# Optimization experiments

Hardware: AMD Instinct MI355X
Metric: run time of the kernel (lower is better)

## Reference

```python
"""One inference step of a single-layer hybrid decoder: parallel RetNet retention and GLA
branches merged by per-channel sigmoid gates, then a gated ConvFFN channel mixer.

Inputs:
  x_prompt   (BATCH, SEQ, D_MODEL)          new prompt sequences, positions 0..SEQ-1
  x_sample   (DEC_BATCH, DEC_SEQ, D_MODEL)  new tokens at positions PAST_LEN..PAST_LEN+DEC_SEQ-1
  state_ret  (DEPTH, DEC_BATCH, RET_HEADS, RET_DK, RET_DV)  retention recurrent state
  state_gla  (DEPTH, DEC_BATCH, GLA_HEADS, GLA_DK, GLA_DV)  GLA recurrent state
  cache_conv (DEPTH, DEC_BATCH, CONV_WIDTH-1, D_FF)         last up-projected rows of the ConvFFN
  followed by the weights (leading DEPTH axis) and the final norm gain.

Outputs (tuple):
  y_prompt          (BATCH, SEQ, D_MODEL)
  y_sample          (DEC_BATCH, DEC_SEQ, D_MODEL)
  ret_state_prompt  (DEPTH, BATCH, RET_HEADS, RET_DK, RET_DV)
  ret_state_sample  (DEPTH, DEC_BATCH, RET_HEADS, RET_DK, RET_DV)
  gla_state_prompt  (DEPTH, BATCH, GLA_HEADS, GLA_DK, GLA_DV)
  gla_state_sample  (DEPTH, DEC_BATCH, GLA_HEADS, GLA_DK, GLA_DV)
  conv_prompt       (DEPTH, BATCH, CONV_WIDTH-1, D_FF)
  conv_sample       (DEPTH, DEC_BATCH, CONV_WIDTH-1, D_FF)
"""
import jax, jax.numpy as jnp
from jax import lax

D_MODEL = 1024
BATCH = 8
SEQ = 2048
DEPTH = 1
DEC_BATCH = 128
DEC_SEQ = 4
PAST_LEN = 16384

RET_HEADS = 4
RET_DK = 128
RET_DV = 128
GLA_HEADS = 4
GLA_DK = 64
GLA_DV = 128
GLA_GATE_RANK = 16
GLA_GATE_TAU = 16.0
D_FF = 2816
CONV_WIDTH = 3
CHUNK = 64
ROPE_BASE = 10000.0
EPS = 1e-6

SPLIT_SIZES = (RET_HEADS * RET_DK, RET_HEADS * RET_DK, RET_HEADS * RET_DV, RET_HEADS * RET_DV,
               GLA_HEADS * GLA_DK, GLA_HEADS * GLA_DK, GLA_HEADS * GLA_DV, GLA_HEADS * GLA_DV,
               GLA_GATE_RANK, D_MODEL, D_MODEL)
D_IN = (2 * RET_HEADS * RET_DK + 2 * RET_HEADS * RET_DV + 2 * GLA_HEADS * GLA_DK
        + 2 * GLA_HEADS * GLA_DV + GLA_GATE_RANK + 2 * D_MODEL)


def rmsnorm(x, g):
    xf = x.astype(jnp.float32)
    y = xf * lax.rsqrt(jnp.mean(xf * xf, axis=-1, keepdims=True) + EPS)
    return (y * g.astype(jnp.float32)).astype(x.dtype)


def group_rmsnorm(o, g):
    B, L, H, dv = o.shape
    of = o.astype(jnp.float32)
    y = of * lax.rsqrt(jnp.mean(of * of, axis=-1, keepdims=True) + EPS)
    y = y.reshape(B, L, H * dv) * g.astype(jnp.float32)
    return y.astype(o.dtype)


def rotary(t, pos):
    half = t.shape[-1] // 2
    inv = ROPE_BASE ** (-jnp.arange(half, dtype=jnp.float32) / half)
    ang = pos[:, None] * inv[None, :]
    cos = jnp.cos(ang)[None, :, None, :]
    sin = jnp.sin(ang)[None, :, None, :]
    tf = t.astype(jnp.float32)
    t1, t2 = tf[..., :half], tf[..., half:]
    out = jnp.concatenate([t1 * cos - t2 * sin, t1 * sin + t2 * cos], axis=-1)
    return out.astype(t.dtype)


def chunked_gated_linear(q, k, v, log_a, s0):
    '''Per-token causal recurrence S_t = diag(a_t) S_{t-1} + k_t^T v_t, o_t = q_t S_t,
    evaluated in chunks. q,k,log_a: (B,L,H,dk); v: (B,L,H,dv); s0: (B,H,dk,dv).'''
    B, L, H, dk = q.shape
    dv = v.shape[-1]
    C = CHUNK if L % CHUNK == 0 else L
    n = L // C

    def to_chunks(t):
        return t.astype(jnp.float32).reshape(B, n, C, H, t.shape[-1]).transpose(1, 0, 3, 2, 4)

    qc, kc, vc, ac = to_chunks(q), to_chunks(k), to_chunks(v), to_chunks(log_a)
    mask = jnp.tril(jnp.ones((C, C), dtype=bool))

    def step(S, inp):
        qi, ki, vi, ai = inp
        b = jnp.cumsum(ai, axis=2)
        b_last = b[:, :, -1:, :]
        q_dec = qi * jnp.exp(b)
        k_dec = ki * jnp.exp(-b)
        scores = jnp.einsum('bhid,bhjd->bhij', q_dec, k_dec)
        scores = jnp.where(mask, scores, 0.0)
        o = (jnp.einsum('bhij,bhjv->bhiv', scores, vi)
             + jnp.einsum('bhid,bhdv->bhiv', q_dec, S))
        k_tail = ki * jnp.exp(b_last - b)
        S_new = (jnp.exp(b_last[:, :, 0, :])[..., None] * S
                 + jnp.einsum('bhjd,bhjv->bhdv', k_tail, vi))
        return S_new, o

    S, o = lax.scan(step, s0.astype(jnp.float32), (qc, kc, vc, ac))
    o = o.transpose(1, 0, 3, 2, 4).reshape(B, L, H, dv)
    return o.astype(v.dtype), S.astype(s0.dtype)


def causal_dwconv(u, prev, w, b):
    L = u.shape[1]
    ext = jnp.concatenate([prev.astype(u.dtype), u], axis=1)
    out = b + ext[:, 0:L] * w[0]
    for i in range(1, CONV_WIDTH):
        out = out + ext[:, i:i + L] * w[i]
    return out, ext[:, -(CONV_WIDTH - 1):]


def split_cols(p):
    outs, start = [], 0
    for s in SPLIT_SIZES:
        outs.append(p[..., start:start + s])
        start += s
    return outs


def layer(x, pos, s_ret, s_gla, conv_prev, ln1, w_in, w_gate_up, b_gate_up, g_ret, g_gla,
          w_ret_out, w_gla_out, w_o, ln2, w_up, conv_w, conv_b, w_down):
    B, L, _ = x.shape
    n = rmsnorm(x, ln1)
    proj = n @ w_in
    rq, rk, rv, rg, gq, gk, gv, gg, ga, m_r, m_g = split_cols(proj)

    rq = rotary(rq.reshape(B, L, RET_HEADS, RET_DK), pos)
    rk = rotary(rk.reshape(B, L, RET_HEADS, RET_DK), pos) * (RET_DK ** -0.5)
    rv = rv.reshape(B, L, RET_HEADS, RET_DV)
    log_gamma = jnp.log(1.0 - 2.0 ** (-5.0 - jnp.arange(RET_HEADS, dtype=jnp.float32)))
    log_g = jnp.broadcast_to(log_gamma[None, None, :, None], (B, L, RET_HEADS, RET_DK))
    o_r, s_ret_new = chunked_gated_linear(rq, rk, rv, log_g, s_ret)
    y_r = (group_rmsnorm(o_r, g_ret) * jax.nn.silu(rg)) @ w_ret_out

    z = (ga @ w_gate_up + b_gate_up).astype(jnp.float32)
    log_a = (jax.nn.log_sigmoid(z) / GLA_GATE_TAU).reshape(B, L, GLA_HEADS, GLA_DK)
    gq = gq.reshape(B, L, GLA_HEADS, GLA_DK) * (GLA_DK ** -0.5)
    gk = gk.reshape(B, L, GLA_HEADS, GLA_DK)
    gv = gv.reshape(B, L, GLA_HEADS, GLA_DV)
    o_g, s_gla_new = chunked_gated_linear(gq, gk, gv, log_a, s_gla)
    y_g = (group_rmsnorm(o_g, g_gla) * jax.nn.silu(gg)) @ w_gla_out

    mix = jax.nn.sigmoid(m_r) * y_r + jax.nn.sigmoid(m_g) * y_g
    h = x + mix @ w_o

    n2 = rmsnorm(h, ln2)
    up = n2 @ w_up
    u, vv = up[..., :D_FF], up[..., D_FF:]
    uc, conv_tail = causal_dwconv(u, conv_prev, conv_w, conv_b)
    h = h + (jax.nn.gelu(uc, approximate=False) * vv) @ w_down
    return h, s_ret_new, s_gla_new, conv_tail


def setup_inputs(seed: int = 0) -> dict:
    key = jax.random.key(seed)
    ks = jax.random.split(key, 24)
    f32 = jnp.float32

    def nrm(k, shape, scale):
        return jax.random.normal(k, shape, f32) * scale

    def gain(k, shape):
        return 1.0 + 0.02 * jax.random.normal(k, shape, f32)

    return {
        'x_prompt': nrm(ks[0], (BATCH, SEQ, D_MODEL), 1.0),
        'x_sample': nrm(ks[1], (DEC_BATCH, DEC_SEQ, D_MODEL), 1.0),
        'state_ret': nrm(ks[2], (DEPTH, DEC_BATCH, RET_HEADS, RET_DK, RET_DV), 0.3),
        'state_gla': nrm(ks[3], (DEPTH, DEC_BATCH, GLA_HEADS, GLA_DK, GLA_DV), 0.3),
        'cache_conv': nrm(ks[4], (DEPTH, DEC_BATCH, CONV_WIDTH - 1, D_FF), 1.0),
        'ln1': gain(ks[5], (DEPTH, D_MODEL)),
        'w_in': nrm(ks[6], (DEPTH, D_MODEL, D_IN), D_MODEL ** -0.5),
        'w_gate_up': nrm(ks[7], (DEPTH, GLA_GATE_RANK, GLA_HEADS * GLA_DK), GLA_GATE_RANK ** -0.5),
        'b_gate_up': nrm(ks[8], (DEPTH, GLA_HEADS * GLA_DK), 0.1),
        'g_ret': gain(ks[9], (DEPTH, RET_HEADS * RET_DV)),
        'g_gla': gain(ks[10], (DEPTH, GLA_HEADS * GLA_DV)),
        'w_ret_out': nrm(ks[11], (DEPTH, RET_HEADS * RET_DV, D_MODEL), (RET_HEADS * RET_DV) ** -0.5),
        'w_gla_out': nrm(ks[12], (DEPTH, GLA_HEADS * GLA_DV, D_MODEL), (GLA_HEADS * GLA_DV) ** -0.5),
        'w_o': nrm(ks[13], (DEPTH, D_MODEL, D_MODEL), D_MODEL ** -0.5),
        'ln2': gain(ks[14], (DEPTH, D_MODEL)),
        'w_up': nrm(ks[15], (DEPTH, D_MODEL, 2 * D_FF), D_MODEL ** -0.5),
        'conv_w': nrm(ks[16], (DEPTH, CONV_WIDTH, D_FF), CONV_WIDTH ** -0.5),
        'conv_b': nrm(ks[17], (DEPTH, D_FF), 0.02),
        'w_down': nrm(ks[18], (DEPTH, D_FF, D_MODEL), D_FF ** -0.5),
        'ln_f': gain(ks[19], (D_MODEL,)),
    }


def reference(x_prompt, x_sample, state_ret, state_gla, cache_conv, ln1, w_in, w_gate_up,
              b_gate_up, g_ret, g_gla, w_ret_out, w_gla_out, w_o, ln2, w_up, conv_w, conv_b,
              w_down, ln_f):
    Bp, Lp, _ = x_prompt.shape
    Ls = x_sample.shape[1]
    dt = x_prompt.dtype
    pos_p = jnp.arange(Lp, dtype=jnp.float32)
    pos_s = PAST_LEN + jnp.arange(Ls, dtype=jnp.float32)

    hp, hs = x_prompt, x_sample
    rp, rs, gp, gs, cp, cs = [], [], [], [], [], []
    for l in range(DEPTH):
        wl = (ln1[l], w_in[l], w_gate_up[l], b_gate_up[l], g_ret[l], g_gla[l], w_ret_out[l],
              w_gla_out[l], w_o[l], ln2[l], w_up[l], conv_w[l], conv_b[l], w_down[l])
        zr = jnp.zeros((Bp, RET_HEADS, RET_DK, RET_DV), dt)
        zg = jnp.zeros((Bp, GLA_HEADS, GLA_DK, GLA_DV), dt)
        zc = jnp.zeros((Bp, CONV_WIDTH - 1, D_FF), dt)
        hp, sr_p, sg_p, cv_p = layer(hp, pos_p, zr, zg, zc, *wl)
        hs, sr_s, sg_s, cv_s = layer(hs, pos_s, state_ret[l], state_gla[l], cache_conv[l], *wl)
        rp.append(sr_p); rs.append(sr_s)
        gp.append(sg_p); gs.append(sg_s)
        cp.append(cv_p); cs.append(cv_s)

    y_prompt = rmsnorm(hp, ln_f)
    y_sample = rmsnorm(hs, ln_f)
    return (y_prompt, y_sample, jnp.stack(rp), jnp.stack(rs), jnp.stack(gp), jnp.stack(gs),
            jnp.stack(cp), jnp.stack(cs))
```

## Files before the change

kernel.hip:

```cpp
#include <hip/hip_runtime.h>
#include <hip/hip_cooperative_groups.h>
#include <cstdio>
namespace cg = cooperative_groups;

#define LAS __attribute__((address_space(3)))
#define DI __device__ __forceinline__
typedef unsigned short bf16_t;
typedef short bf16x8 __attribute__((ext_vector_type(8)));
typedef short s16x4 __attribute__((ext_vector_type(4)));
typedef float f32x4 __attribute__((ext_vector_type(4)));
typedef float f32x2 __attribute__((ext_vector_type(2)));
typedef float f32x16 __attribute__((ext_vector_type(16)));
typedef unsigned u32x4 __attribute__((ext_vector_type(4)));
typedef unsigned u32x2 __attribute__((ext_vector_type(2)));
typedef __bf16 bf16x2_t __attribute__((ext_vector_type(2)));

constexpr int T_TOK = 16896, TP = 16384, DM = 1024, DIN = 5648, NPROJ = 5632, DFF = 2816, NUP = 5632;
constexpr float EPS = 1e-6f;
constexpr size_t OUT_Y = 0, OUT_RSP = 17301504, OUT_RSS = OUT_RSP + 524288, OUT_GSP = OUT_RSS + 8388608, OUT_GSS = OUT_GSP + 262144,
                 OUT_CP = OUT_GSS + 4194304, OUT_CS = OUT_CP + 45056, OUT_END = OUT_CS + 720896;
constexpr size_t WS_WIN = 0, WS_WMIX = WS_WIN + (size_t)NPROJ * DM * 2, WS_WO = WS_WMIX + (size_t)DM * DM * 2, WS_WUP = WS_WO + (size_t)DM * DM * 2,
                 WS_WDN = WS_WUP + (size_t)NUP * DM * 2, WS_PROJ = WS_WDN + (size_t)DM * DFF * 2;
constexpr size_t SEG512 = (size_t)T_TOK * 512 * 2, SEG256 = (size_t)T_TOK * 256 * 2, SEG1024 = (size_t)T_TOK * 1024 * 2;
constexpr size_t PQ_R = WS_PROJ, PK_R = PQ_R + SEG512, PV_R = PK_R + SEG512, PG_R = PV_R + SEG512, PQ_G = PG_R + SEG512, PK_G = PQ_G + SEG256,
// ... 11 lines not shown

struct Params {
    const float *x_prompt, *x_sample, *state_ret, *state_gla, *cache_conv, *ln1, *w_in, *w_gate_up, *b_gate_up, *g_ret, *g_gla, *w_ret_out, *w_gla_out,
        *w_o, *ln2, *w_up, *conv_w, *conv_b, *w_down, *ln_f;
    float* out; unsigned char* ws;
};

DI unsigned pk2(float lo, float hi) { f32x2 v = {lo, hi}; bf16x2_t b = __builtin_convertvector(v, bf16x2_t); return __builtin_bit_cast(unsigned, b); }
DI float bflo(unsigned w) { return __uint_as_float(w << 16); }
DI float bfhi(unsigned w) { return __uint_as_float(w & 0xffff0000u); }
DI float wave_sum(float v) {
#pragma unroll
    for (int o = 1; o < 64; o <<= 1) v += __shfl_xor(v, o);
    return v;
}
DI float sigmoidf_(float x) { return 1.f / (1.f + __expf(-x)); }
DI const float* x_row(const Params& p, int tok) { return tok < TP ? p.x_prompt + (size_t)tok * DM : p.x_sample + (size_t)(tok - TP) * DM; }
#define LDS_WAIT() asm volatile("s_waitcnt lgkmcnt(0)" ::: "memory")

#define XB_TMO      128
#define XB_XCNT(j)  (256  + 64 * (j))
#define XB_XSUB(j)  (1280 + 64 * (j))
#define XB_XGEN(j)  (2304 + 64 * (j))
#define XB_TOP      3328
#define XB_TOPGEN   3392
#define XCD_BAR_WORDS 3456
#define XB_SPIN_CAP (1u << 22)
DI unsigned xb_ld(unsigned* p) { return __hip_atomic_load(p, __ATOMIC_RELAXED, __HIP_MEMORY_SCOPE_AGENT); }
DI unsigned xb_add(unsigned* p, unsigned v) { return __hip_atomic_fetch_add(p, v, __ATOMIC_RELAXED, __HIP_MEMORY_SCOPE_AGENT); }
DI unsigned xb_xcc_id() { return (unsigned)__builtin_amdgcn_s_getreg((3 << 11) | 20) & 0xFu; }
#define XB_SPIN(cond, bar) do { unsigned _sp = 0; while (cond) { __builtin_amdgcn_s_sleep(1); \
// ... 178 lines not shown
    unsigned char* ws; const float* rstd1; const float* bcum; const float* ropec; const float* ropes;
    DI void mid(AccT&, const Unit&, int, int, int, int) const {}
    DI void operator()(const AccT& acc, const Unit& u, int wr, int wc, int fr, int fq) const {
        const int pn = u.pn; int seg, pn0;
        if (pn < 8) { seg = pn >> 1; pn0 = seg * 2; } else if (pn == 8) { seg = 4; pn0 = 8; } else if (pn == 9) { seg = 5; pn0 = 9; }
        else if (pn < 12) { seg = 6; pn0 = 10; } else if (pn < 14) { seg = 7; pn0 = 12; } else if (pn < 18) { seg = 8; pn0 = 14; } else { seg = 9; pn0 = 18; }
        size_t segoff; int ld;
        switch (seg) { case 0: segoff = PQ_R; ld = 512; break; case 1: segoff = PK_R; ld = 512; break; case 2: segoff = PV_R; ld = 512; break; case 3: segoff = PG_R; ld = 512; break;
            case 4: segoff = PQ_G; ld = 256; break; case 5: segoff = PK_G; ld = 256; break; case 6: segoff = PV_G; ld = 512; break; case 7: segoff = PG_G; ld = 512; break;
            case 8: segoff = PM_R; ld = 1024; break; default: segoff = PM_G; ld = 1024; break; }
        bf16_t* base = (bf16_t*)(ws + segoff);
        const int lc0 = (pn - pn0) * 256 + wc * 32 + 8 * fq;
        const int row0 = u.pm * 256 + wr * 64 + fr;
        if (seg <= 1) {
            const int i0 = 16 * wc + 4 * fq;
#pragma unroll
            for (int ai = 0; ai < 2; ++ai)
#pragma unroll
                for (int m = 0; m < 4; ++m) {
                    const int row = row0 + ai * 128 + m * 16; const float rs = rstd1[row];
                    int posidx, ic; if (row < TP) { posidx = row & 2047; ic = row & 63; } else { const int s = row - TP; posidx = 2048 + (s & 3); ic = s & 3; }
                    const f32x4 c4 = *(const f32x4*)(ropec + posidx * 64 + i0), s4 = *(const f32x4*)(ropes + posidx * 64 + i0);
#pragma unroll
                    for (int bj = 0; bj < 2; ++bj) {
                        const int head = (pn - pn0) * 2 + bj;
                        const float lg2 = log2f(1.f - exp2f(-5.f - (float)head));
                        const float dec = (seg == 0) ? exp2f((float)(ic + 1) * lg2) : exp2f(-(float)(ic + 1) * lg2) * 0.08838834764831845f;
                        const f32x4 t1 = acc[ai][bj][m][0] * rs, t2 = acc[ai][bj][m][1] * rs;
                        const f32x4 o1 = (t1 * c4 - t2 * s4) * dec, o2 = (t1 * s4 + t2 * c4) * dec;
                        bf16_t* rp = base + (size_t)row * 512 + head * 128 + i0;
                        u32x2 w1, w2; w1.x = pk2(o1[0], o1[1]); w1.y = pk2(o1[2], o1[3]); w2.x = pk2(o2[0], o2[1]); w2.y = pk2(o2[2], o2[3]);
                        *(u32x2*)rp = w1; *(u32x2*)(rp + 64) = w2;
                    }
                }
            return;
        }
#pragma unroll
        for (int ai = 0; ai < 2; ++ai)
#pragma unroll
            for (int m = 0; m < 4; ++m) {
                const int row = row0 + ai * 128 + m * 16; const float rs = rstd1[row];
#pragma unroll
// ... 5 lines not shown
                        if (seg == 4) {
#pragma unroll
                            for (int e = 0; e < 4; ++e) { v0[e] *= 0.125f * __expf(b0[e]); v1[e] *= 0.125f * __expf(b1[e]); }
                        } else {
#pragma unroll
                            for (int e = 0; e < 4; ++e) { v0[e] *= __expf(-b0[e]); v1[e] *= __expf(-b1[e]); }
                        }
                    } else if (seg == 3 || seg == 7) {
#pragma unroll
                        for (int e = 0; e < 4; ++e) { v0[e] = v0[e] * sigmoidf_(v0[e]); v1[e] = v1[e] * sigmoidf_(v1[e]); }
                    } else if (seg >= 8) {
#pragma unroll
                        for (int e = 0; e < 4; ++e) { v0[e] = sigmoidf_(v0[e]); v1[e] = sigmoidf_(v1[e]); }
                    }
                    u32x4 w; w.x = pk2(v0[0], v0[1]); w.y = pk2(v0[2], v0[3]); w.z = pk2(v1[0], v1[1]); w.w = pk2(v1[2], v1[3]);
                    *(u32x4*)(base + (size_t)row * ld + lc) = w;
                }
            }
    }
};
struct EpiMix {
    static constexpr bool PERM = true, MIDK = true;
    const bf16_t* mr; const bf16_t* mg; bf16_t* mix;
    DI void mid(AccT& acc, const Unit& u, int wr, int wc, int fr, int fq) const {
        int row0 = u.pm * 256 + wr * 64 + fr, c0 = u.pn * 256 + wc * 32 + 8 * fq;
        asm volatile("" : "+v"(row0), "+v"(c0));
#pragma unroll
        for (int ai = 0; ai < 2; ++ai)
#pragma unroll
            for (int m = 0; m < 4; ++m) {
                const int row = row0 + ai * 128 + m * 16;
#pragma unroll
                for (int bj = 0; bj < 2; ++bj) {
                    const u32x4 a = *(const u32x4*)(mr + (size_t)row * 1024 + c0 + bj * 128), b = *(const u32x4*)(mg + (size_t)row * 1024 + c0 + bj * 128);
                    f32x4 r0, r1;
                    r0[0] = bflo(a.x) / fmaxf(bflo(b.x), 1e-30f); r0[1] = bfhi(a.x) / fmaxf(bfhi(b.x), 1e-30f); r0[2] = bflo(a.y) / fmaxf(bflo(b.y), 1e-30f); r0[3] = bfhi(a.y) / fmaxf(bfhi(b.y), 1e-30f);
                    r1[0] = bflo(a.z) / fmaxf(bflo(b.z), 1e-30f); r1[1] = bfhi(a.z) / fmaxf(bfhi(b.z), 1e-30f); r1[2] = bflo(a.w) / fmaxf(bflo(b.w), 1e-30f); r1[3] = bfhi(a.w) / fmaxf(bfhi(b.w), 1e-30f);
                    acc[ai][bj][m][0] *= r0; acc[ai][bj][m][1] *= r1;
                }
                __builtin_amdgcn_sched_barrier(0);
            }
    }
    DI void operator()(const AccT& acc, const Unit& u, int wr, int wc, int fr, int fq) const {
        const int row0 = u.pm * 256 + wr * 64 + fr, c0 = u.pn * 256 + wc * 32 + 8 * fq;
#pragma unroll
        for (int ai = 0; ai < 2; ++ai)
#pragma unroll
            for (int m = 0; m < 4; ++m) {
                const int row = row0 + ai * 128 + m * 16;
#pragma unroll
                for (int bj = 0; bj < 2; ++bj) {
                    const u32x4 b = *(const u32x4*)(mg + (size_t)row * 1024 + c0 + bj * 128);
// ... 159 lines not shown
    for (int i = 0; i < 32; ++i) { const int kk = 2 * i + (lane >> 5); tv[i] = src[(size_t)(k0 + kk) * ldsrc + srccol]; }
    if (scale) {
#pragma unroll
        for (int i = 0; i < 32; ++i) tv[i] *= scale[k0 + 2 * i + (lane >> 5)];
    }
#pragma unroll
    for (int i = 0; i < 32; ++i) scr[(2 * i + (lane >> 5)) * 33 + (lane & 31)] = tv[i];
    LDS_WAIT();
    const int c = lane & 7;
#pragma unroll
    for (int j = 0; j < 4; ++j) { const int n = (lane >> 3) + 8 * j; const LAS float* s = scr + (8 * c) * 33 + n;
        u32x4 o; o.x = pk2(s[0 * 33], s[1 * 33]); o.y = pk2(s[2 * 33], s[3 * 33]); o.z = pk2(s[4 * 33], s[5 * 33]); o.w = pk2(s[6 * 33], s[7 * 33]);
        *(u32x4*)(dst + (size_t)(n0dst + n) * lddst + k0dst + 8 * c) = o; }
    LDS_WAIT();
}
DI float log_sigmoid(float z) { return fminf(z, 0.f) - log1pf(expf(-fabsf(z))); }

DI void phase0(const Params& p, LAS unsigned char* lds) {
    int tid = threadIdx.x; asm volatile("" : "+v"(tid));
    const int lane = tid & 63, wave = tid >> 6;
    unsigned char* ws = p.ws;
    LAS bf16_t* wga = (LAS bf16_t*)lds;
    LAS float* gas = (LAS float*)(lds + 33024);
    LAS float* scr = (LAS float*)(lds + 41216 + wave * 8448);
    bf16_t* xb = (bf16_t*)((unsigned char*)p.out + 0);
    float* rstd1 = (float*)(ws + WS_RSTD1); float* bcum = (float*)(ws + WS_SH); float* ebl = (float*)(ws + WS_EBL);
    { const int gt = blockIdx.x * 512 + tid, ng = gridDim.x * 512;
      float* ssq2 = (float*)(ws + WS_SSQ2);
      for (int i = gt; i < T_TOK; i += ng) ssq2[i] = 0.f;
      float* rc = (float*)(ws + WS_ROPEC); float* rsn = (float*)(ws + WS_ROPES);
      for (int i = gt; i < 2052 * 64; i += ng) { const int pi = i >> 6, fi = i & 63; const double pos = (double)(pi < 2048 ? pi : 16384 + (pi - 2048));
          const double inv = exp(-(double)fi * (9.210340371976184 / 64.0)); const double ang = pos * inv; const double kk = rint(ang * 0.15915494309189535);
          const float r = (float)(ang - kk * 6.283185307179586); rc[i] = cosf(r); rsn[i] = sinf(r); } }
    if (blockIdx.x < 132) {
        for (int k = tid; k < DM; k += 512) { const float g = p.ln1[k]; const float* s = p.w_in + (size_t)k * DIN + 3584;
#pragma unroll
            for (int r = 0; r < 16; r += 2) { const unsigned w = pk2(s[r] * g, s[r + 1] * g); wga[r * 1032 + k] = (bf16_t)(w & 0xffffu); wga[(r + 1) * 1032 + k] = (bf16_t)(w >> 16); } }
        __syncthreads();
        for (int u = blockIdx.x; u < 132; u += gridDim.x) {
            const int r16 = lane & 15, kq = lane >> 4, t0 = u * 128 + wave * 16, row = t0 + r16;
            const float* xr = x_row(p, row);
            f32x4 acc = {0.f, 0.f, 0.f, 0.f}; float ss = 0.f;
            for (int ks = 0; ks < 32; ks += 8) {
                f32x4 v[8][2];
#pragma unroll
                for (int q = 0; q < 8; ++q) { v[q][0] = *(const f32x4*)(xr + (ks + q) * 32 + kq * 8); v[q][1] = *(const f32x4*)(xr + (ks + q) * 32 + kq * 8 + 4); }
#pragma unroll
                for (int q = 0; q < 8; ++q) {
                    const f32x4 a0 = v[q][0], a1 = v[q][1];
                    ss += a0[0] * a0[0] + a0[1] * a0[1] + a0[2] * a0[2] + a0[3] * a0[3] + a1[0] * a1[0] + a1[1] * a1[1] + a1[2] * a1[2] + a1[3] * a1[3];
                    u32x4 w; w.x = pk2(a0[0], a0[1]); w.y = pk2(a0[2], a0[3]); w.z = pk2(a1[0], a1[1]); w.w = pk2(a1[2], a1[3]);
                    *(u32x4*)(xb + (size_t)row * DM + (ks + q) * 32 + kq * 8) = w;
                    const bf16x8 bfrag = *(const LAS bf16x8*)(wga + r16 * 1032 + (ks + q) * 32 + kq * 8);
                    acc = __builtin_amdgcn_mfma_f32_16x16x32_bf16(__builtin_bit_cast(bf16x8, w), bfrag, acc, 0, 0, 0);
                }
            }
            ss += __shfl_xor(ss, 16); ss += __shfl_xor(ss, 32);
            const float rs = rsqrtf(ss * (1.f / DM) + EPS);
            if (kq == 0) rstd1[row] = rs;
#pragma unroll
            for (int j = 0; j < 4; ++j) { const float rj = __shfl(rs, kq * 4 + j); gas[(wave * 16 + kq * 4 + j) * 16 + r16] = acc[j] * rj; }
            __syncthreads();
            {
                const int c = tid & 255, half = tid >> 8;
                float wg[16];
#pragma unroll
                for (int r = 0; r < 16; ++r) wg[r] = p.w_gate_up[r * 256 + c];
                const float bias = p.b_gate_up[c];
                const int tokb = u * 128 + half * 64; const bool samp = tokb >= TP;
                float cum = 0.f;
                for (int i = 0; i < 64; ++i) {
                    const LAS f32x4* gp = (const LAS f32x4*)(gas + (half * 64 + i) * 16);
                    const f32x4 g0 = gp[0], g1 = gp[1], g2 = gp[2], g3 = gp[3];
                    float z = bias;
                    z += g0[0] * wg[0] + g0[1] * wg[1] + g0[2] * wg[2] + g0[3] * wg[3] + g1[0] * wg[4] + g1[1] * wg[5] + g1[2] * wg[6] + g1[3] * wg[7];
                    z += g2[0] * wg[8] + g2[1] * wg[9] + g2[2] * wg[10] + g2[3] * wg[11] + g3[0] * wg[12] + g3[1] * wg[13] + g3[2] * wg[14] + g3[3] * wg[15];
                    const float ls = log_sigmoid(z) * (1.f / 16.f);
                    const bool reset = samp ? ((i & 3) == 0) : (i == 0);
                    cum = reset ? ls : cum + ls;
                    const int tok = tokb + i;
                    bcum[(size_t)tok * 256 + c] = cum;
                    if (samp) { if ((i & 3) == 3) ebl[(size_t)(256 + ((tok - TP) >> 2)) * 256 + c] = expf(cum); }
                    else if (i == 63) ebl[(size_t)(tok >> 6) * 256 + c] = expf(cum);
                }
            }
            __syncthreads();
        }
    }
    {
        const int gw = blockIdx.x * 8 + wave, ngw = gridDim.x * 8;
        constexpr int I_IN = 16 * 176, I_MX = 8 * 32, I_O = 16 * 32, I_UP = 16 * 176, I_DN = 44 * 32, NIT = I_IN + 2 * I_MX + I_O + I_UP + I_DN;
        for (int it = gw; it < NIT; it += ngw) {
            int r = it; const int nl = lane & 31;
            if (r < I_IN) { const int kb = r / 176, nb = r % 176, n = nb * 32 + nl; int sc;
                if (n < 1024) { const int pp = n & 127; sc = (n & ~127) + (((pp & 7) < 4) ? 4 * (pp >> 3) + (pp & 7) : 64 + 4 * (pp >> 3) + (pp & 7) - 4); }
                else sc = n < 3584 ? n : n + 16;
                transpose_item(p.w_in, DIN, sc, kb * 64, p.ln1, (bf16_t*)(ws + WS_WIN), DM, nb * 32, kb * 64, scr, lane); continue; }
            r -= I_IN;
// ... 16 lines not shown
    const int h = lane >> 5, blk = (lane >> 4) & 1, q = (lane & 15) >> 2, pp = lane & 3;
    return img_off<DK>(16 * ks + 8 * h + 4 * t + q, 4 * c + 2 * blk + (pp >> 1)) + 8 * (pp & 1);
}
DI bf16x8 tr_frag(LAS unsigned char* a0, LAS unsigned char* a1) {
    const s16x4 lo = __builtin_amdgcn_ds_read_tr16_b64_v4i16((LAS s16x4*)a0), hi = __builtin_amdgcn_ds_read_tr16_b64_v4i16((LAS s16x4*)a1);
    return __builtin_shufflevector(lo, hi, 0, 1, 2, 3, 4, 5, 6, 7);
}
DI bf16x8 pack8(const f32x16& x, int s) {
    u32x4 w; w.x = pk2(x[8 * s + 0], x[8 * s + 1]); w.y = pk2(x[8 * s + 2], x[8 * s + 3]); w.z = pk2(x[8 * s + 4], x[8 * s + 5]); w.w = pk2(x[8 * s + 6], x[8 * s + 7]);
    return __builtin_bit_cast(bf16x8, w);
}
#define MFMA32(a, b, c) __builtin_amdgcn_mfma_f32_32x32x16_bf16((a), (b), (c), 0, 0, 0)

constexpr int P2_BUF = 49152, P2_QO = 0, P2_KO = 16384, P2_VO = 32768, P2_P = 98304, P2_SSQ = P2_P + 64 * 144, P2_EBL = P2_SSQ + 1024;

template <int DK> DI void chain_prompt(const Params& p, LAS unsigned char* lds, const int branch, const int b, const int head) {
    constexpr int NDB = DK / 32, NCH = DK / 8, QLD = 4 * DK, NQI = (64 * NCH) / 512;
    int tid0 = threadIdx.x; asm volatile("" : "+v"(tid0));
    const int w = __builtin_amdgcn_readfirstlane(tid0 >> 6);
    int tid = tid0, lane = tid0 & 63, h = lane >> 5, r = lane & 31;
    unsigned char* ws = p.ws;
    const bf16_t* Q = (const bf16_t*)(ws + (branch == 0 ? PQ_R : PQ_G)) + head * DK;
    const bf16_t* K = (const bf16_t*)(ws + (branch == 0 ? PK_R : PK_G)) + head * DK;
    const bf16_t* V = (const bf16_t*)(ws + (branch == 0 ? PV_R : PV_G)) + head * 128;
    const bf16_t* G = (const bf16_t*)(ws + (branch == 0 ? PG_R : PG_G)) + head * 128;
    const float* ebl = (const float*)(ws + WS_EBL);
    bf16_t* arg = (bf16_t*)((unsigned char*)p.out + SEG1024) + branch * 512 + head * 128;
    const float* gain = (branch == 0 ? p.g_ret : p.g_gla) + head * 128;
    const int tok0 = b * 2048;
    const float lg2 = log2f(1.f - exp2f(-5.f - (float)head));
    const float ret_ebl = exp2f(64.f * lg2);
    f32x16 S[NDB];
#pragma unroll
    for (int d = 0; d < NDB; ++d)
#pragma unroll
        for (int i = 0; i < 16; ++i) S[d][i] = 0.f;
    f32x4 gn[4];
    if (w < 4) {
#pragma unroll
        for (int g = 0; g < 4; ++g) gn[g] = *(const f32x4*)(gain + 32 * w + 8 * g + 4 * h);
    }
    u32x4 rq[NQI], rk[NQI], rv[2]; float rebl = 0.f;
#define P2_LOAD(c) do { const int tb = tok0 + 64 * (c); \
        _Pragma("unroll") for (int i = 0; i < NQI; ++i) { const int idx = tid + 512 * i, rr = idx / NCH, ch = idx % NCH; \
            rq[i] = *(const u32x4*)(Q + (size_t)(tb + rr) * QLD + ch * 8); rk[i] = *(const u32x4*)(K + (size_t)(tb + rr) * QLD + ch * 8); } \
        _Pragma("unroll") for (int i = 0; i < 2; ++i) { const int idx = tid + 512 * i, rr = idx >> 4, ch = idx & 15; rv[i] = *(const u32x4*)(V + (size_t)(tb + rr) * 512 + ch * 8); } \
        if (DK == 64 && tid < 64) rebl = ebl[(size_t)(b * 32 + (c)) * 256 + head * 64 + tid]; } while (0)
#define P2_STORE(buf) do { LAS unsigned char* bb = lds + (buf) * P2_BUF; \
        _Pragma("unroll") for (int i = 0; i < NQI; ++i) { const int idx = tid + 512 * i, rr = idx / NCH, ch = idx % NCH; \
            *(LAS u32x4*)(bb + P2_QO + img_off<DK>(rr, ch)) = rq[i]; *(LAS u32x4*)(bb + P2_KO + img_off<DK>(rr, ch)) = rk[i]; } \
        _Pragma("unroll") for (int i = 0; i < 2; ++i) { const int idx = tid + 512 * i, rr = idx >> 4, ch = idx & 15; *(LAS u32x4*)(bb + P2_VO + img_off<128>(rr, ch)) = rv[i]; } \
        if (DK == 64 && tid < 64) *(LAS float*)(lds + P2_EBL + (buf) * 256 + tid * 4) = rebl; } while (0)
    P2_LOAD(0); P2_STORE(0);
    __syncthreads();
    for (int c = 0; c < 32; ++c) {
        tid = tid0; asm volatile("" : "+v"(tid)); lane = tid & 63; h = lane >> 5; r = lane & 31;
        LAS unsigned char* bb = lds + (c & 1) * P2_BUF;
        LAS unsigned char* qi = bb + P2_QO; LAS unsigned char* ki = bb + P2_KO; LAS unsigned char* vi = bb + P2_VO;
        if (c + 1 < 32) P2_LOAD(c + 1);
        u32x2 gt[2][4];
        if (w < 4) {
            {   const int tbg = tok0 + 64 * c;
#pragma unroll
                for (int ib = 0; ib < 2; ++ib)
#pragma unroll
                    for (int g = 0; g < 4; ++g) gt[ib][g] = *(const u32x2*)(G + (size_t)(tbg + 32 * ib + r) * 512 + 32 * w + 8 * g + 4 * h); }
        }
        if (w >= 4 && w < 7) {
            const int ws_ = w - 4;
            const int jb = (ws_ == 2) ? 1 : 0, ib = (ws_ == 0) ? 0 : 1;
            f32x16 pt;
#pragma unroll
            for (int i = 0; i < 16; ++i) pt[i] = 0.f;
#pragma unroll
            for (int s = 0; s < DK / 16; ++s) {
                const bf16x8 a = *(const LAS bf16x8*)(ki + img_off<DK>(32 * jb + r, 2 * s + h)), bq = *(const LAS bf16x8*)(qi + img_off<DK>(32 * ib + r, 2 * s + h));
                pt = MFMA32(a, bq, pt);
            }
            if (jb == ib) {
#pragma unroll
                for (int i = 0; i < 16; ++i) { const int j = (i & 3) + 8 * (i >> 2) + 4 * h; pt[i] = (j <= r) ? pt[i] : 0.f; }
            }
#pragma unroll
            for (int g = 0; g < 4; ++g) { u32x2 o; o.x = pk2(pt[4 * g], pt[4 * g + 1]); o.y = pk2(pt[4 * g + 2], pt[4 * g + 3]);
                *(LAS u32x2*)(lds + P2_P + (32 * ib + r) * 144 + (32 * jb + 8 * g + 4 * h) * 2) = o; }
        }
        f32x16 ot[2];
        bf16x8 vf[4];
        if (w < 4) {
#pragma unroll
            for (int s = 0; s < 4; ++s) vf[s] = tr_frag(vi + tr_addr<128>(lane, w, s, 0), vi + tr_addr<128>(lane, w, s, 1));
#pragma unroll
            for (int ib = 0; ib < 2; ++ib)
#pragma unroll
                for (int i = 0; i < 16; ++i) ot[ib][i] = 0.f;
#pragma unroll
            for (int d = 0; d < NDB; ++d)
#pragma unroll
                for (int s2 = 0; s2 < 2; ++s2) {
                    const bf16x8 sfr = pack8(S[d], s2);
#pragma unroll
                    for (int ib = 0; ib < 2; ++ib) {
                        const s16x4 lo = *(const LAS s16x4*)(qi + img_off<DK>(32 * ib + r, 4 * d + 2 * s2) + 8 * h), hi = *(const LAS s16x4*)(qi + img_off<DK>(32 * ib + r, 4 * d + 2 * s2 + 1) + 8 * h);
                        const bf16x8 bq = __builtin_shufflevector(lo, hi, 0, 1, 2, 3, 4, 5, 6, 7);
                        ot[ib] = MFMA32(sfr, bq, ot[ib]);
                    }
                }
#pragma unroll
            for (int d = 0; d < NDB; ++d) {
#pragma unroll
// ... 1 lines not shown
                    const bf16x8 a = tr_frag(ki + tr_addr<DK>(lane, d, s, 0), ki + tr_addr<DK>(lane, d, s, 1));
                    S[d] = MFMA32(a, vf[s], S[d]);
                }
                if (DK == 128) {
#pragma unroll
                    for (int i = 0; i < 16; ++i) S[d][i] *= ret_ebl;
                } else {
                    const LAS float* eb = (const LAS float*)(lds + P2_EBL + (c & 1) * 256) + 32 * d + 4 * h;
#pragma unroll
                    for (int g = 0; g < 4; ++g) { const f32x4 e4 = *(const LAS f32x4*)(eb + 8 * g);
#pragma unroll
                        for (int e = 0; e < 4; ++e) S[d][4 * g + e] *= e4[e]; }
                }
            }
        }
        __syncthreads();
        if (w < 4) {
#pragma unroll
            for (int ib = 0; ib < 2; ++ib) {
#pragma unroll
                for (int s = 0; s < (ib == 0 ? 2 : 4); ++s) {
                    const bf16x8 bp = *(const LAS bf16x8*)(lds + P2_P + (32 * ib + r) * 144 + (16 * s + 8 * h) * 2);
                    ot[ib] = MFMA32(vf[s], bp, ot[ib]);
                }
            }
#pragma unroll
            for (int ib = 0; ib < 2; ++ib) { float ss = 0.f;
#pragma unroll
                for (int i = 0; i < 16; ++i) ss += ot[ib][i] * ot[ib][i];
                ss += __shfl_xor(ss, 32);
                if (h == 0) *(LAS float*)(lds + P2_SSQ + (w * 64 + 32 * ib + r) * 4) = ss; }
        }
        if (c + 1 < 32) P2_STORE((c + 1) & 1);
        __syncthreads();
        if (w < 4) {
            asm volatile("" : "+v"(lane)); h = lane >> 5; r = lane & 31;
            const int tb = tok0 + 64 * c;
#pragma unroll
            for (int ib = 0; ib < 2; ++ib) {
                const LAS float* sq = (const LAS float*)(lds + P2_SSQ) + 32 * ib + r;
                const float tot = sq[0] + sq[64] + sq[128] + sq[192];
                const float rs = rsqrtf(tot * (1.f / 128.f) + EPS);
#pragma unroll
                for (int g = 0; g < 4; ++g) {
                    const u32x2 gg = gt[ib][g];
                    u32x2 o; o.x = pk2(ot[ib][4 * g] * rs * gn[g][0] * bflo(gg.x), ot[ib][4 * g + 1] * rs * gn[g][1] * bfhi(gg.x));
                    o.y = pk2(ot[ib][4 * g + 2] * rs * gn[g][2] * bflo(gg.y), ot[ib][4 * g + 3] * rs * gn[g][3] * bfhi(gg.y));
                    *(u32x2*)(arg + (size_t)(tb + 32 * ib + r) * 1024 + 32 * w + 8 * g + 4 * h) = o;
                }
            }
        }
    }
#undef P2_LOAD
#undef P2_STORE
    if (w < 4) {
        lane = tid0 & 63; h = lane >> 5; r = lane & 31;
        float* so = p.out + (branch == 0 ? OUT_RSP : OUT_GSP) + (size_t)(b * 4 + head) * DK * 128;
#pragma unroll
        for (int d = 0; d < NDB; ++d)
#pragma unroll
            for (int i = 0; i < 16; ++i) so[(size_t)(32 * d + (i & 3) + 8 * (i >> 2) + 4 * h) * 128 + 32 * w + r] = S[d][i];
    }
    __syncthreads();
}

template <int DK> DI void sample_unit(const Params& p, LAS unsigned char* lds, const int branch, const int b, const int head) {
    int tid = threadIdx.x; asm volatile("" : "+v"(tid));
    unsigned char* ws = p.ws;
    const bf16_t* Q = (const bf16_t*)(ws + (branch == 0 ? PQ_R : PQ_G)) + head * DK;
    const bf16_t* K = (const bf16_t*)(ws + (branch == 0 ? PK_R : PK_G)) + head * DK;
    const bf16_t* V = (const bf16_t*)(ws + (branch == 0 ? PV_R : PV_G)) + head * 128;
    const bf16_t* G = (const bf16_t*)(ws + (branch == 0 ? PG_R : PG_G)) + head * 128;
// ... 48 lines not shown
#pragma unroll
        for (int dg = 0; dg < 16; ++dg) o += op[(dg * 4 + i) * 128 + v];
#pragma unroll
        for (int j = 0; j < 4; ++j) o += Ps[i * 4 + j] * vs[j * 128 + v];
        const float s = wave_sum(o * o);
        if ((tid & 63) == 0) ssq[tid >> 6] = s;
        __syncthreads();
        const float rs = rsqrtf((ssq[2 * i] + ssq[2 * i + 1]) * (1.f / 128.f) + EPS);
        const float gate = __uint_as_float((unsigned)G[(size_t)(tok0 + i) * 512 + v] << 16);
        const unsigned wv = pk2(o * rs * gain[v] * gate, 0.f);
        arg[(size_t)(tok0 + i) * 1024 + v] = (bf16_t)(wv & 0xffffu);
    }
    __syncthreads();
}

DI void phase2(const Params& p, LAS unsigned char* lds) {
    const int G = gridDim.x, bx = blockIdx.x;
    const int nchb = G > 64 ? 64 : G;
    if (bx < nchb) {
        for (int c = bx; c < 64; c += nchb) {
            const int branch = c >> 5, bh = c & 31;
#ifndef NO_CH128
            if (branch == 0) chain_prompt<128>(p, lds, 0, bh >> 2, bh & 3);
#endif
#ifndef NO_CH64
            if (branch == 1) chain_prompt<64>(p, lds, 1, bh >> 2, bh & 3);
#endif
        }
    }
    const int nsb = G > 64 ? G - 64 : G, sb = G > 64 ? bx - 64 : bx;
    if (sb >= 0) {
        for (int u = sb; u < 1024; u += nsb) {
            const int branch = u >> 9, bh = u & 511;
#ifndef NO_SMP
            if (branch == 0) sample_unit<128>(p, lds, 0, bh >> 2, bh & 3); else sample_unit<64>(p, lds, 1, bh >> 2, bh & 3);
#endif
        }
    }
}

template <bool DRY> DI void phase_final(const Params& p) {
    const int lane = threadIdx.x & 63, gw = blockIdx.x * 8 + (threadIdx.x >> 6), ngw = gridDim.x * 8;
    for (int row = gw; row < T_TOK; row += ngw) {
        f32x4* hp = (f32x4*)(p.out + (size_t)row * DM) + lane;
        f32x4 v[4]; float s = 0.f;
#pragma unroll
        for (int j = 0; j < 4; ++j) v[j] = hp[64 * j];
        if (row >= TP) {
            const float* part = (const float*)(p.ws + WS_PART) + (size_t)((row - TP) & 255) * 256 + 4 * lane;
#pragma unroll
            for (int j = 0; j < 4; ++j) { const int su = ((row - TP) >> 8) * 4 + j;
                for (int kp = 0; kp < 11; ++kp) v[j] += *(const f32x4*)(part + (size_t)(su * 11 + kp) * 65536); }
// ... 27 lines not shown
    xcd_barrier(xbar);
#if defined(DUP_PH) && DUP_PH == 0
    phase0(p, lds);
    xcd_barrier(xbar);
#endif
    PH(1) {
        pg8::Gemm g{xb, (const bf16_t*)(ws + WS_WIN), T_TOK, NPROJ, DM, DM, DM, 256}; pg8::StaticOrder S; S.init(T_TOK, NPROJ, G, bx);
        EpiProj E{ws, (const float*)(ws + WS_RSTD1), (const float*)(ws + WS_SH), (const float*)(ws + WS_ROPEC), (const float*)(ws + WS_ROPES)};
        pg8::gemm_phase<EpiProj, pg8::StaticOrder, 16>(lds, g, S, E);
#if defined(DUP_PH) && DUP_PH == 1
        xcd_barrier(xbar);
        pg8::gemm_phase<EpiProj, pg8::StaticOrder, 16>(lds, g, S, E);
#endif
    }
    xcd_barrier(xbar);
    PH(2) phase2(p, lds);
    xcd_barrier(xbar);
#if defined(DUP_PH) && DUP_PH == 2
    phase2(p, lds);
    xcd_barrier(xbar);
#endif
    PH(3) {
        pg8::Gemm g{arg, (const bf16_t*)(ws + WS_WMIX), T_TOK, DM, DM, DM, DM, 256}; pg8::StaticOrder S; S.init(T_TOK, DM, G, bx);
        EpiMix E{(const bf16_t*)(ws + PM_R), (const bf16_t*)(ws + PM_G), (bf16_t*)(ws + WS_MIX)};
        pg8::gemm_phase<EpiMix, pg8::StaticOrder, 16>(lds, g, S, E);
#if defined(DUP_PH) && DUP_PH == 3
        xcd_barrier(xbar);
        pg8::gemm_phase<EpiMix, pg8::StaticOrder, 16>(lds, g, S, E);
#endif
    }
    xcd_barrier(xbar);
    PH(4) {
        pg8::Gemm g{(const bf16_t*)(ws + WS_MIX), (const bf16_t*)(ws + WS_WO), T_TOK, DM, DM, DM, DM, 256}; pg8::StaticOrder S; S.init(T_TOK, DM, G, bx);
        EpiH E{p.x_prompt, p.x_sample, p.out, (bf16_t*)(ws + WS_SH), (float*)(ws + WS_SSQ2)};
// ... 56 lines not shown
```

Before: 1.126 ms.

## Split prompt recurrence chains into segments, parallelize phase0, use fast intrinsics

The prompt chains now run in two passes when the grid has 256 blocks. In the first pass, three segments per chain each compute a local state and a decay product from zero and write them into scratch space inside the output buffer. In the second pass, every segment rebuilds its incoming state from the earlier partials and processes only its own 8 chunks, so 256 blocks share the serial chain work instead of 64. Phase0 now splits each row's K dimension across wave pairs, covers 264 units instead of 132, and computes the gate cumsum in two halves combined through LDS. Smaller edits swap in rcp/exp2/log intrinsics, hoist a per-head log computation, and use nontemporal stores, at some cost in numerical accuracy. The extra xcd barrier and the scratch writes into p.out are new overhead and correctness risks.

Result: faster. 986.6 us (-12.4%).

```diff
diff --git a/kernel.hip b/kernel.hip
--- a/kernel.hip
+++ b/kernel.hip
@@ -49,7 +49,7 @@
     for (int o = 1; o < 64; o <<= 1) v += __shfl_xor(v, o);
     return v;
 }
-DI float sigmoidf_(float x) { return 1.f / (1.f + __expf(-x)); }
+DI float sigmoidf_(float x) { return __builtin_amdgcn_rcpf(1.f + __expf(-x)); }
 DI const float* x_row(const Params& p, int tok) { return tok < TP ? p.x_prompt + (size_t)tok * DM : p.x_sample + (size_t)(tok - TP) * DM; }
 #define LDS_WAIT() asm volatile("s_waitcnt lgkmcnt(0)" ::: "memory")
 
@@ -258,6 +258,9 @@
         const int row0 = u.pm * 256 + wr * 64 + fr;
         if (seg <= 1) {
             const int i0 = 16 * wc + 4 * fq;
+            float lg2h[2];
+#pragma unroll
+            for (int bj = 0; bj < 2; ++bj) lg2h[bj] = log2f(1.f - exp2f(-5.f - (float)((pn - pn0) * 2 + bj)));
 #pragma unroll
             for (int ai = 0; ai < 2; ++ai)
 #pragma unroll
@@ -268,8 +271,8 @@
 #pragma unroll
                     for (int bj = 0; bj < 2; ++bj) {
                         const int head = (pn - pn0) * 2 + bj;
-                        const float lg2 = log2f(1.f - exp2f(-5.f - (float)head));
-                        const float dec = (seg == 0) ? exp2f((float)(ic + 1) * lg2) : exp2f(-(float)(ic + 1) * lg2) * 0.08838834764831845f;
+                        const float lg2 = lg2h[bj];
+                        const float dec = (seg == 0) ? __builtin_amdgcn_exp2f((float)(ic + 1) * lg2) : __builtin_amdgcn_exp2f(-(float)(ic + 1) * lg2) * 0.08838834764831845f;
                         const f32x4 t1 = acc[ai][bj][m][0] * rs, t2 = acc[ai][bj][m][1] * rs;
                         const f32x4 o1 = (t1 * c4 - t2 * s4) * dec, o2 = (t1 * s4 + t2 * c4) * dec;
                         bf16_t* rp = base + (size_t)row * 512 + head * 128 + i0;
@@ -305,7 +308,7 @@
                         for (int e = 0; e < 4; ++e) { v0[e] = sigmoidf_(v0[e]); v1[e] = sigmoidf_(v1[e]); }
                     }
                     u32x4 w; w.x = pk2(v0[0], v0[1]); w.y = pk2(v0[2], v0[3]); w.z = pk2(v1[0], v1[1]); w.w = pk2(v1[2], v1[3]);
-                    *(u32x4*)(base + (size_t)row * ld + lc) = w;
+                    __builtin_nontemporal_store(w, (u32x4*)(base + (size_t)row * ld + lc));
                 }
             }
     }
@@ -325,8 +328,8 @@
                 for (int bj = 0; bj < 2; ++bj) {
                     const u32x4 a = *(const u32x4*)(mr + (size_t)row * 1024 + c0 + bj * 128), b = *(const u32x4*)(mg + (size_t)row * 1024 + c0 + bj * 128);
                     f32x4 r0, r1;
-                    r0[0] = bflo(a.x) / fmaxf(bflo(b.x), 1e-30f); r0[1] = bfhi(a.x) / fmaxf(bfhi(b.x), 1e-30f); r0[2] = bflo(a.y) / fmaxf(bflo(b.y), 1e-30f); r0[3] = bfhi(a.y) / fmaxf(bfhi(b.y), 1e-30f);
-                    r1[0] = bflo(a.z) / fmaxf(bflo(b.z), 1e-30f); r1[1] = bfhi(a.z) / fmaxf(bfhi(b.z), 1e-30f); r1[2] = bflo(a.w) / fmaxf(bflo(b.w), 1e-30f); r1[3] = bfhi(a.w) / fmaxf(bfhi(b.w), 1e-30f);
+                    r0[0] = bflo(a.x) * __builtin_amdgcn_rcpf(fmaxf(bflo(b.x), 1e-30f)); r0[1] = bfhi(a.x) * __builtin_amdgcn_rcpf(fmaxf(bfhi(b.x), 1e-30f)); r0[2] = bflo(a.y) * __builtin_amdgcn_rcpf(fmaxf(bflo(b.y), 1e-30f)); r0[3] = bfhi(a.y) * __builtin_amdgcn_rcpf(fmaxf(bfhi(b.y), 1e-30f));
+                    r1[0] = bflo(a.z) * __builtin_amdgcn_rcpf(fmaxf(bflo(b.z), 1e-30f)); r1[1] = bfhi(a.z) * __builtin_amdgcn_rcpf(fmaxf(bfhi(b.z), 1e-30f)); r1[2] = bflo(a.w) * __builtin_amdgcn_rcpf(fmaxf(bflo(b.w), 1e-30f)); r1[3] = bfhi(a.w) * __builtin_amdgcn_rcpf(fmaxf(bfhi(b.w), 1e-30f));
                     acc[ai][bj][m][0] *= r0; acc[ai][bj][m][1] *= r1;
                 }
                 __builtin_amdgcn_sched_barrier(0);
@@ -516,7 +519,7 @@
         *(u32x4*)(dst + (size_t)(n0dst + n) * lddst + k0dst + 8 * c) = o; }
     LDS_WAIT();
 }
-DI float log_sigmoid(float z) { return fminf(z, 0.f) - log1pf(expf(-fabsf(z))); }
+DI float log_sigmoid(float z) { return fminf(z, 0.f) - __logf(1.f + __expf(-fabsf(z))); }
 
 DI void phase0(const Params& p, LAS unsigned char* lds) {
     int tid = threadIdx.x; asm volatile("" : "+v"(tid));
@@ -534,16 +537,23 @@
       for (int i = gt; i < 2052 * 64; i += ng) { const int pi = i >> 6, fi = i & 63; const double pos = (double)(pi < 2048 ? pi : 16384 + (pi - 2048));
           const double inv = exp(-(double)fi * (9.210340371976184 / 64.0)); const double ang = pos * inv; const double kk = rint(ang * 0.15915494309189535);
           const float r = (float)(ang - kk * 6.283185307179586); rc[i] = cosf(r); rsn[i] = sinf(r); } }
-    if (blockIdx.x < 132) {
+    {
+        LAS float* accp = (LAS float*)(lds + 41216);
+        LAS float* ssp = accp + 2048;
+        LAS float* tot = ssp + 128;
         for (int k = tid; k < DM; k += 512) { const float g = p.ln1[k]; const float* s = p.w_in + (size_t)k * DIN + 3584;
-#pragma unroll
-            for (int r = 0; r < 16; r += 2) { const unsigned w = pk2(s[r] * g, s[r + 1] * g); wga[r * 1032 + k] = (bf16_t)(w & 0xffffu); wga[(r + 1) * 1032 + k] = (bf16_t)(w >> 16); } }
+            const f32x4 s0 = *(const f32x4*)s, s1 = *(const f32x4*)(s + 4), s2 = *(const f32x4*)(s + 8), s3 = *(const f32x4*)(s + 12);
+            const float sv[16] = {s0[0], s0[1], s0[2], s0[3], s1[0], s1[1], s1[2], s1[3], s2[0], s2[1], s2[2], s2[3], s3[0], s3[1], s3[2], s3[3]};
+#pragma unroll
+            for (int r = 0; r < 16; r += 2) { const unsigned w = pk2(sv[r] * g, sv[r + 1] * g); wga[r * 1032 + k] = (bf16_t)(w & 0xffffu); wga[(r + 1) * 1032 + k] = (bf16_t)(w >> 16); } }
         __syncthreads();
-        for (int u = blockIdx.x; u < 132; u += gridDim.x) {
-            const int r16 = lane & 15, kq = lane >> 4, t0 = u * 128 + wave * 16, row = t0 + r16;
-            const float* xr = x_row(p, row);
+        for (int u = blockIdx.x; u < 264; u += gridDim.x) {
+            const int r16 = lane & 15, kq = lane >> 4, rg = wave & 3, kh = wave >> 2, row = u * 64 + rg * 16 + r16;
+            const float* xr = x_row(p, row) + kh * 512;
+            bf16_t* xbr = xb + (size_t)row * DM + kh * 512;
+            const LAS bf16_t* wgr = wga + r16 * 1032 + kh * 512;
             f32x4 acc = {0.f, 0.f, 0.f, 0.f}; float ss = 0.f;
-            for (int ks = 0; ks < 32; ks += 8) {
+            for (int ks = 0; ks < 16; ks += 8) {
                 f32x4 v[8][2];
 #pragma unroll
                 for (int q = 0; q < 8; ++q) { v[q][0] = *(const f32x4*)(xr + (ks + q) * 32 + kq * 8); v[q][1] = *(const f32x4*)(xr + (ks + q) * 32 + kq * 8 + 4); }
@@ -552,16 +562,21 @@
                     const f32x4 a0 = v[q][0], a1 = v[q][1];
                     ss += a0[0] * a0[0] + a0[1] * a0[1] + a0[2] * a0[2] + a0[3] * a0[3] + a1[0] * a1[0] + a1[1] * a1[1] + a1[2] * a1[2] + a1[3] * a1[3];
                     u32x4 w; w.x = pk2(a0[0], a0[1]); w.y = pk2(a0[2], a0[3]); w.z = pk2(a1[0], a1[1]); w.w = pk2(a1[2], a1[3]);
-                    *(u32x4*)(xb + (size_t)row * DM + (ks + q) * 32 + kq * 8) = w;
-                    const bf16x8 bfrag = *(const LAS bf16x8*)(wga + r16 * 1032 + (ks + q) * 32 + kq * 8);
+                    *(u32x4*)(xbr + (ks + q) * 32 + kq * 8) = w;
+                    const bf16x8 bfrag = *(const LAS bf16x8*)(wgr + (ks + q) * 32 + kq * 8);
                     acc = __builtin_amdgcn_mfma_f32_16x16x32_bf16(__builtin_bit_cast(bf16x8, w), bfrag, acc, 0, 0, 0);
                 }
             }
             ss += __shfl_xor(ss, 16); ss += __shfl_xor(ss, 32);
-            const float rs = rsqrtf(ss * (1.f / DM) + EPS);
-            if (kq == 0) rstd1[row] = rs;
-#pragma unroll
-            for (int j = 0; j < 4; ++j) { const float rj = __shfl(rs, kq * 4 + j); gas[(wave * 16 + kq * 4 + j) * 16 + r16] = acc[j] * rj; }
+            if (kq == 0) ssp[kh * 64 + rg * 16 + r16] = ss;
+#pragma unroll
+            for (int j = 0; j < 4; ++j) accp[(kh * 64 + rg * 16 + kq * 4 + j) * 16 + r16] = acc[j];
+            __syncthreads();
+#pragma unroll
+            for (int e = 0; e < 2; ++e) { const int idx = tid + 512 * e, lr = idx >> 4;
+                const float rs = rsqrtf((ssp[lr] + ssp[64 + lr]) * (1.f / DM) + EPS);
+                gas[idx] = (accp[idx] + accp[1024 + idx]) * rs;
+                if ((idx & 15) == 0) rstd1[u * 64 + lr] = rs; }
             __syncthreads();
             {
                 const int c = tid & 255, half = tid >> 8;
@@ -569,21 +584,27 @@
 #pragma unroll
                 for (int r = 0; r < 16; ++r) wg[r] = p.w_gate_up[r * 256 + c];
                 const float bias = p.b_gate_up[c];
-                const int tokb = u * 128 + half * 64; const bool samp = tokb >= TP;
-                float cum = 0.f;
-                for (int i = 0; i < 64; ++i) {
-                    const LAS f32x4* gp = (const LAS f32x4*)(gas + (half * 64 + i) * 16);
+                const int tokb = u * 64 + half * 32; const bool samp = tokb >= TP;
+                float ls[32]; float cum = 0.f;
+#pragma unroll
+                for (int i = 0; i < 32; ++i) {
+                    const LAS f32x4* gp = (const LAS f32x4*)(gas + (half * 32 + i) * 16);
                     const f32x4 g0 = gp[0], g1 = gp[1], g2 = gp[2], g3 = gp[3];
                     float z = bias;
                     z += g0[0] * wg[0] + g0[1] * wg[1] + g0[2] * wg[2] + g0[3] * wg[3] + g1[0] * wg[4] + g1[1] * wg[5] + g1[2] * wg[6] + g1[3] * wg[7];
                     z += g2[0] * wg[8] + g2[1] * wg[9] + g2[2] * wg[10] + g2[3] * wg[11] + g3[0] * wg[12] + g3[1] * wg[13] + g3[2] * wg[14] + g3[3] * wg[15];
-                    const float ls = log_sigmoid(z) * (1.f / 16.f);
-                    const bool reset = samp ? ((i & 3) == 0) : (i == 0);
-                    cum = reset ? ls : cum + ls;
+                    ls[i] = log_sigmoid(z) * (1.f / 16.f); cum += ls[i];
+                }
+                if (half == 0) tot[c] = cum;
+                __syncthreads();
+                cum = (half == 1 && !samp) ? tot[c] : 0.f;
+#pragma unroll
+                for (int i = 0; i < 32; ++i) {
+                    cum = (samp && (i & 3) == 0) ? ls[i] : cum + ls[i];
                     const int tok = tokb + i;
                     bcum[(size_t)tok * 256 + c] = cum;
                     if (samp) { if ((i & 3) == 3) ebl[(size_t)(256 + ((tok - TP) >> 2)) * 256 + c] = expf(cum); }
-                    else if (i == 63) ebl[(size_t)(tok >> 6) * 256 + c] = expf(cum);
+                    else if (half == 1 && i == 31) ebl[(size_t)(tok >> 6) * 256 + c] = expf(cum);
                 }
             }
             __syncthreads();
@@ -630,7 +651,7 @@
 
 constexpr int P2_BUF = 49152, P2_QO = 0, P2_KO = 16384, P2_VO = 32768, P2_P = 98304, P2_SSQ = P2_P + 64 * 144, P2_EBL = P2_SSQ + 1024;
 
-template <int DK> DI void chain_prompt(const Params& p, LAS unsigned char* lds, const int branch, const int b, const int head) {
+template <int DK, bool FULL> DI void chain_prompt(const Params& p, LAS unsigned char* lds, const int branch, const int b, const int head, const int c0, const int nc, const int nprev, const bool write_final) {
     constexpr int NDB = DK / 32, NCH = DK / 8, QLD = 4 * DK, NQI = (64 * NCH) / 512;
     int tid0 = threadIdx.x; asm volatile("" : "+v"(tid0));
     const int w = __builtin_amdgcn_readfirstlane(tid0 >> 6);
@@ -646,6 +667,9 @@
     const int tok0 = b * 2048;
     const float lg2 = log2f(1.f - exp2f(-5.f - (float)head));
     const float ret_ebl = exp2f(64.f * lg2);
+    const int chain = branch * 32 + b * 4 + head;
+    float* Lbuf = (float*)p.out + (size_t)chain * 3 * 16384;
+    float* Dbuf = (float*)p.out + (size_t)64 * 3 * 16384 + (size_t)chain * 3 * 64;
     f32x16 S[NDB];
 #pragma unroll
     for (int d = 0; d < NDB; ++d)
@@ -655,7 +679,20 @@
     if (w < 4) {
 #pragma unroll
         for (int g = 0; g < 4; ++g) gn[g] = *(const f32x4*)(gain + 32 * w + 8 * g + 4 * h);
-    }
+        if (FULL) {
+            for (int sg = 0; sg < nprev; ++sg) {
+#pragma unroll
+                for (int d = 0; d < NDB; ++d)
+#pragma unroll
+                    for (int i = 0; i < 16; ++i) {
+                        const int dd = 32 * d + (i & 3) + 8 * (i >> 2) + 4 * h;
+                        const float dec = (DK == 128) ? exp2f(64.f * (float)nc * lg2) : Dbuf[sg * 64 + dd];
+                        S[d][i] = (sg == 0 ? 0.f : S[d][i] * dec) + Lbuf[(size_t)sg * 16384 + (size_t)dd * 128 + 32 * w + r];
+                    }
+            }
+        }
+    }
+    float dprod = 1.f;
     u32x4 rq[NQI], rk[NQI], rv[2]; float rebl = 0.f;
 #define P2_LOAD(c) do { const int tb = tok0 + 64 * (c); \
         _Pragma("unroll") for (int i = 0; i < NQI; ++i) { const int idx = tid + 512 * i, rr = idx / NCH, ch = idx % NCH; \
@@ -667,22 +704,24 @@
             *(LAS u32x4*)(bb + P2_QO + img_off<DK>(rr, ch)) = rq[i]; *(LAS u32x4*)(bb + P2_KO + img_off<DK>(rr, ch)) = rk[i]; } \
         _Pragma("unroll") for (int i = 0; i < 2; ++i) { const int idx = tid + 512 * i, rr = idx >> 4, ch = idx & 15; *(LAS u32x4*)(bb + P2_VO + img_off<128>(rr, ch)) = rv[i]; } \
         if (DK == 64 && tid < 64) *(LAS float*)(lds + P2_EBL + (buf) * 256 + tid * 4) = rebl; } while (0)
-    P2_LOAD(0); P2_STORE(0);
+    P2_LOAD(c0); P2_STORE(c0 & 1);
+    dprod *= rebl;
     __syncthreads();
-    for (int c = 0; c < 32; ++c) {
+    const int cend = c0 + nc;
+    for (int c = c0; c < cend; ++c) {
         tid = tid0; asm volatile("" : "+v"(tid)); lane = tid & 63; h = lane >> 5; r = lane & 31;
         LAS unsigned char* bb = lds + (c & 1) * P2_BUF;
         LAS unsigned char* qi = bb + P2_QO; LAS unsigned char* ki = bb + P2_KO; LAS unsigned char* vi = bb + P2_VO;
-        if (c + 1 < 32) P2_LOAD(c + 1);
+        if (c + 1 < cend) { P2_LOAD(c + 1); dprod *= rebl; }
         u32x2 gt[2][4];
-        if (w < 4) {
+        if (FULL && w < 4) {
             {   const int tbg = tok0 + 64 * c;
 #pragma unroll
                 for (int ib = 0; ib < 2; ++ib)
 #pragma unroll
                     for (int g = 0; g < 4; ++g) gt[ib][g] = *(const u32x2*)(G + (size_t)(tbg + 32 * ib + r) * 512 + 32 * w + 8 * g + 4 * h); }
         }
-        if (w >= 4 && w < 7) {
+        if (FULL && w >= 4 && w < 7) {
             const int ws_ = w - 4;
             const int jb = (ws_ == 2) ? 1 : 0, ib = (ws_ == 0) ? 0 : 1;
             f32x16 pt;
@@ -710,6 +749,7 @@
             for (int ib = 0; ib < 2; ++ib)
 #pragma unroll
                 for (int i = 0; i < 16; ++i) ot[ib][i] = 0.f;
+            if (FULL)
 #pragma unroll
             for (int d = 0; d < NDB; ++d)
 #pragma unroll
@@ -741,8 +781,8 @@
                 }
             }
         }
-        __syncthreads();
-        if (w < 4) {
+        if (FULL) __syncthreads();
+        if (FULL && w < 4) {
 #pragma unroll
             for (int ib = 0; ib < 2; ++ib) {
 #pragma unroll
@@ -758,9 +798,9 @@
                 ss += __shfl_xor(ss, 32);
                 if (h == 0) *(LAS float*)(lds + P2_SSQ + (w * 64 + 32 * ib + r) * 4) = ss; }
         }
-        if (c + 1 < 32) P2_STORE((c + 1) & 1);
+        if (c + 1 < cend) P2_STORE((c + 1) & 1);
         __syncthreads();
-        if (w < 4) {
+        if (FULL && w < 4) {
             asm volatile("" : "+v"(lane)); h = lane >> 5; r = lane & 31;
             const int tb = tok0 + 64 * c;
 #pragma unroll
@@ -780,9 +820,10 @@
     }
 #undef P2_LOAD
 #undef P2_STORE
-    if (w < 4) {
+    if (!FULL && DK == 64 && tid0 < 64) Dbuf[nprev * 64 + tid0] = dprod;
+    if (w < 4 && (write_final || !FULL)) {
         lane = tid0 & 63; h = lane >> 5; r = lane & 31;
-        float* so = p.out + (branch == 0 ? OUT_RSP : OUT_GSP) + (size_t)(b * 4 + head) * DK * 128;
+        float* so = FULL ? p.out + (branch == 0 ? OUT_RSP : OUT_GSP) + (size_t)(b * 4 + head) * DK * 128 : Lbuf + (size_t)nprev * 16384;
 #pragma unroll
         for (int d = 0; d < NDB; ++d)
 #pragma unroll
@@ -861,28 +902,26 @@
     __syncthreads();
 }
 
-DI void phase2(const Params& p, LAS unsigned char* lds) {
+template <bool FULL> DI void chain_call(const Params& p, LAS unsigned char* lds, int chain, int c0, int nc, int nprev, bool wf) {
+    const int branch = chain >> 5, bh = chain & 31;
+    if (branch == 0) chain_prompt<128, FULL>(p, lds, 0, bh >> 2, bh & 3, c0, nc, nprev, wf); else chain_prompt<64, FULL>(p, lds, 1, bh >> 2, bh & 3, c0, nc, nprev, wf);
+}
+DI void sample_call(const Params& p, LAS unsigned char* lds, int u) {
+    const int branch = u >> 9, bh = u & 511;
+    if (branch == 0) sample_unit<128>(p, lds, 0, bh >> 2, bh & 3); else sample_unit<64>(p, lds, 1, bh >> 2, bh & 3);
+}
+DI void phase2(const Params& p, LAS unsigned char* lds, const XcdBarrier& xbar) {
     const int G = gridDim.x, bx = blockIdx.x;
-    const int nchb = G > 64 ? 64 : G;
-    if (bx < nchb) {
-        for (int c = bx; c < 64; c += nchb) {
-            const int branch = c >> 5, bh = c & 31;
-#ifndef NO_CH128
-            if (branch == 0) chain_prompt<128>(p, lds, 0, bh >> 2, bh & 3);
-#endif
-#ifndef NO_CH64
-            if (branch == 1) chain_prompt<64>(p, lds, 1, bh >> 2, bh & 3);
-#endif
-        }
-    }
-    const int nsb = G > 64 ? G - 64 : G, sb = G > 64 ? bx - 64 : bx;
-    if (sb >= 0) {
-        for (int u = sb; u < 1024; u += nsb) {
-            const int branch = u >> 9, bh = u & 511;
-#ifndef NO_SMP
-            if (branch == 0) sample_unit<128>(p, lds, 0, bh >> 2, bh & 3); else sample_unit<64>(p, lds, 1, bh >> 2, bh & 3);
-#endif
-        }
+    if (G == 256) {
+        const int chain = bx & 63, seg = bx >> 6;
+        if (seg < 3) chain_call<false>(p, lds, chain, 8 * seg, 8, seg, false);
+        else { sample_call(p, lds, bx - 192); sample_call(p, lds, bx - 192 + 64); }
+        xcd_barrier(xbar);
+        chain_call<true>(p, lds, chain, 8 * seg, 8, seg, seg == 3);
+        for (int u = 128 + bx; u < 1024; u += 256) sample_call(p, lds, u);
+    } else {
+        for (int c = bx; c < 64; c += G) chain_call<true>(p, lds, c, 0, 32, 0, true);
+        for (int u = bx; u < 1024; u += G) sample_call(p, lds, u);
     }
 }
 
@@ -940,10 +979,10 @@
 #endif
     }
     xcd_barrier(xbar);
-    PH(2) phase2(p, lds);
+    PH(2) phase2(p, lds, xbar);
     xcd_barrier(xbar);
 #if defined(DUP_PH) && DUP_PH == 2
-    phase2(p, lds);
+    phase2(p, lds, xbar);
     xcd_barrier(xbar);
 #endif
     PH(3) {
```
